# Kernel tuning notes

Hardware: AMD Instinct MI355X
Metric: run time of the kernel (lower is better)

The kernel has to match this reference:

```python
import jax, jax.numpy as jnp
from jax import lax

D_MODEL = 2048
BATCH = 1
SEQ = 16384
DEPTH = 1

HEAD_DIM = 128
ROPE_THETA = 10000.0
Q_BLOCK = 128
LN_EPS = 1e-5
DEEPNORM_ALPHA = (2 * DEPTH) ** 0.25
DEEPNORM_BETA = (8 * DEPTH) ** -0.25
FFN_HIDDEN = 256 * ((8 * D_MODEL // 3 + 255) // 256)

NSA_HEADS = 8
NSA_KV_GROUPS = 2
NSA_HPG = NSA_HEADS // NSA_KV_GROUPS
CMP_BLOCK = 32
CMP_STRIDE = 16
CMP_HIDDEN = 2 * HEAD_DIM
SEL_BLOCK = 64
SEL_TOPK = 16
WIN = 512

DIL_PATTERNS = ((128, 1), (512, 4), (2048, 16))
N_DIL = len(DIL_PATTERNS)
DIL_HPG = 4
DIL_HEADS = N_DIL * DIL_HPG

NSA_Q_W = NSA_HEADS * HEAD_DIM
NSA_KV_W = NSA_KV_GROUPS * HEAD_DIM
NSA_GATE_W = NSA_HEADS * 3
DIL_W = DIL_HEADS * HEAD_DIM
IN_SIZES = (NSA_Q_W, NSA_KV_W, NSA_KV_W, NSA_KV_W, NSA_KV_W, NSA_KV_W, NSA_KV_W, NSA_GATE_W,
            DIL_W, DIL_W, DIL_W, D_MODEL, D_MODEL)
IN_WIDTH = sum(IN_SIZES)
BRANCH_A_W = NSA_HEADS * HEAD_DIM
BRANCH_B_W = DIL_HPG * HEAD_DIM


def _layer_norm(x, g, b):
    xf = x.astype(jnp.float32)
    mu = jnp.mean(xf, -1, keepdims=True)
    var = jnp.mean(jnp.square(xf - mu), -1, keepdims=True)
    y = (xf - mu) * lax.rsqrt(var + LN_EPS) * g.astype(jnp.float32) + b.astype(jnp.float32)
    return y.astype(x.dtype)


def _swiglu(x, w_gate, w_up, w_down):
    return (jax.nn.silu(x @ w_gate) * (x @ w_up)) @ w_down


def _rope(x):
    s = x.shape[-2]
    inv = ROPE_THETA ** (-jnp.arange(0, HEAD_DIM, 2, dtype=jnp.float32) / HEAD_DIM)
    ang = jnp.arange(s, dtype=jnp.float32)[:, None] * inv[None, :]
    cos, sin = jnp.cos(ang), jnp.sin(ang)
    x1, x2 = jnp.split(x.astype(jnp.float32), 2, axis=-1)
    return jnp.concatenate([x1 * cos - x2 * sin, x2 * cos + x1 * sin], -1).astype(x.dtype)


def _masked_softmax(s, mask):
    s = jnp.where(mask, s, -jnp.inf)
    m = jnp.max(s, -1, keepdims=True)
    m = jnp.where(jnp.isfinite(m), m, 0.0)
    e = jnp.exp(s - m)
    d = jnp.sum(e, -1, keepdims=True)
    return e / jnp.where(d > 0, d, 1.0)


def _compress(t, pos, w1, w2):
    s = t.shape[2]
    n_cmp = (s - CMP_BLOCK) // CMP_STRIDE + 1
    idx = jnp.arange(n_cmp)[:, None] * CMP_STRIDE + jnp.arange(CMP_BLOCK)[None, :]
    blk = t[:, :, idx] + pos.astype(t.dtype)
    blk = blk.reshape(blk.shape[:3] + (CMP_BLOCK * HEAD_DIM,))
    return jax.nn.gelu(blk @ w1) @ w2


def _nsa(q, k_cmp, v_cmp, k_slc, v_slc, k_win, v_win, gate_logits,
         ck_pos, ck_w1, ck_w2, cv_pos, cv_w1, cv_w2):
    b, _, s, _ = q.shape
    G, HPG, dh = NSA_KV_GROUPS, NSA_HPG, HEAD_DIM
    scale = dh ** -0.5
    q_plain = q.reshape(b, G, HPG, s, dh)
    q_rot = _rope(q).reshape(b, G, HPG, s, dh)
    kc = _compress(k_cmp, ck_pos, ck_w1, ck_w2)
    vc = _compress(v_cmp, cv_pos, cv_w1, cv_w2)
    n_cmp = kc.shape[2]
    n_sel = s // SEL_BLOCK
    top = min(SEL_TOPK, n_sel)
    cmp_end = jnp.arange(n_cmp) * CMP_STRIDE + CMP_BLOCK - 1
    c0 = jnp.arange(n_cmp) * CMP_STRIDE
    s0 = jnp.arange(n_sel) * SEL_BLOCK
    overlap = jnp.clip(jnp.minimum(c0[:, None] + CMP_BLOCK, s0[None, :] + SEL_BLOCK)
                       - jnp.maximum(c0[:, None], s0[None, :]), 0)
    cmp_to_sel = overlap.astype(jnp.float32) / CMP_STRIDE
    ks = _rope(k_slc).reshape(b, G, n_sel, SEL_BLOCK, dh)
    vs = v_slc.reshape(b, G, n_sel, SEL_BLOCK, dh)
    pad = ((0, 0), (0, 0), (WIN, 0), (0, 0))
    kw = jnp.pad(_rope(k_win), pad)
    vw = jnp.pad(v_win, pad)
    gates = jax.nn.sigmoid(gate_logits.astype(jnp.float32)).reshape(b, s, G, HPG, 3).transpose(0, 2, 3, 1, 4)
    bi = jnp.arange(b)[:, None, None, None]
    gi = jnp.arange(G)[None, :, None, None]
    blk_id = jnp.arange(n_sel)

    def block(i):
        start = i * Q_BLOCK
        t = start + jnp.arange(Q_BLOCK)
        qc = lax.dynamic_slice_in_dim(q_plain, start, Q_BLOCK, axis=3)
        qr = lax.dynamic_slice_in_dim(q_rot, start, Q_BLOCK, axis=3)
        sc = jnp.einsum('bghqd,bgnd->bghqn', qc, kc).astype(jnp.float32) * scale
        pc = _masked_softmax(sc, cmp_end[None, :] <= t[:, None])
        o_cmp = jnp.einsum('bghqn,bgnd->bghqd', pc.astype(vc.dtype), vc)
        imp = jnp.einsum('bghqn,nj->bgqj', pc, cmp_to_sel)
        cur = t // SEL_BLOCK
        valid = blk_id[None, :] <= cur[:, None]
        forced = (blk_id[None, :] == 0) | (blk_id[None, :] == cur[:, None]) | (blk_id[None, :] == cur[:, None] - 1)
        imp = jnp.where(valid, jnp.where(forced, jnp.inf, imp), -jnp.inf)
        _, top_idx = lax.top_k(imp, top)
        k_sel = ks[bi, gi, top_idx].reshape(b, G, Q_BLOCK, top * SEL_BLOCK, dh)
        v_sel = vs[bi, gi, top_idx].reshape(b, G, Q_BLOCK, top * SEL_BLOCK, dh)
        kpos = (top_idx[..., None] * SEL_BLOCK + jnp.arange(SEL_BLOCK)).reshape(b, G, Q_BLOCK, top * SEL_BLOCK)
        sel_mask = kpos <= t[:, None]
        ssl = jnp.einsum('bghqd,bgqkd->bghqk', qr, k_sel).astype(jnp.float32) * scale
        ps = _masked_softmax(ssl, sel_mask[:, :, None])
        o_slc = jnp.einsum('bghqk,bgqkd->bghqd', ps.astype(v_sel.dtype), v_sel)
        kwb = lax.dynamic_slice_in_dim(kw, start, Q_BLOCK + WIN, axis=2)
        vwb = lax.dynamic_slice_in_dim(vw, start, Q_BLOCK + WIN, axis=2)
        wpos = start - WIN + jnp.arange(Q_BLOCK + WIN)
        wmask = (wpos[None, :] >= 0) & (wpos[None, :] <= t[:, None]) & (wpos[None, :] > t[:, None] - WIN)
        sw = jnp.einsum('bghqd,bgkd->bghqk', qr, kwb).astype(jnp.float32) * scale
        pw = _masked_softmax(sw, wmask)
        o_win = jnp.einsum('bghqk,bgkd->bghqd', pw.astype(vwb.dtype), vwb)
        g = lax.dynamic_slice_in_dim(gates, start, Q_BLOCK, axis=3)
        o = g[..., 0:1] * o_cmp + g[..., 1:2] * o_slc + g[..., 2:3] * o_win
        return o.astype(q.dtype)

    out = lax.map(block, jnp.arange(s // Q_BLOCK))
    return out.transpose(1, 0, 4, 2, 3, 5).reshape(b, s, NSA_HEADS * dh)


def _dilated(q, k, v):
    b, _, s, dh = q.shape
    scale = dh ** -0.5
    qg = q.reshape(b, N_DIL, DIL_HPG, s, dh)
    kg = k.reshape(b, N_DIL, DIL_HPG, s, dh)
    vg = v.reshape(b, N_DIL, DIL_HPG, s, dh)

    def block(i):
        start = i * Q_BLOCK
        t = start + jnp.arange(Q_BLOCK)
        qb = lax.dynamic_slice_in_dim(qg, start, Q_BLOCK, axis=3)
        outs, lses = [], []
        for gidx, (win, dil) in enumerate(DIL_PATTERNS):
            n_keys = win // dil + 1
            kpos = t[:, None] - dil * jnp.arange(n_keys)[None, :]
            idx = jnp.maximum(kpos, 0)
            kk = kg[:, gidx][:, :, idx]
            vv = vg[:, gidx][:, :, idx]
            sc = jnp.einsum('bhqd,bhqkd->bhqk', qb[:, gidx], kk).astype(jnp.float32) * scale
            sc = jnp.where(kpos >= 0, sc, -jnp.inf)
            lse = jax.nn.logsumexp(sc, axis=-1)
            p = jnp.exp(sc - lse[..., None])
            outs.append(jnp.einsum('bhqk,bhqkd->bhqd', p.astype(vv.dtype), vv).astype(jnp.float32))
            lses.append(lse)
        w = jax.nn.softmax(jnp.stack(lses), axis=0)
        o = jnp.sum(w[..., None] * jnp.stack(outs), axis=0)
        return o.astype(q.dtype)

    out = lax.map(block, jnp.arange(s // Q_BLOCK))
    return out.transpose(1, 0, 3, 2, 4).reshape(b, s, DIL_HPG * dh)


def _mixer(h, w_in, ck_pos, ck_w1, ck_w2, cv_pos, cv_w1, cv_w2, w_branch_a, w_branch_b, w_o):
    b, s, _ = h.shape
    proj = h @ w_in
    points, acc = [], 0
    for size in IN_SIZES[:-1]:
        acc += size
        points.append(acc)
    (q_a, kc, vc, ksl, vsl, kwn, vwn, g_nsa, q_b, k_b, v_b, g_a, g_b) = jnp.split(proj, points, axis=-1)

    def heads(t, n):
        return t.reshape(b, s, n, HEAD_DIM).transpose(0, 2, 1, 3)

    y_a = _nsa(heads(q_a, NSA_HEADS), heads(kc, NSA_KV_GROUPS), heads(vc, NSA_KV_GROUPS),
               heads(ksl, NSA_KV_GROUPS), heads(vsl, NSA_KV_GROUPS), heads(kwn, NSA_KV_GROUPS),
               heads(vwn, NSA_KV_GROUPS), g_nsa, ck_pos, ck_w1, ck_w2, cv_pos, cv_w1, cv_w2) @ w_branch_a
    y_b = _dilated(_rope(heads(q_b, DIL_HEADS)), _rope(heads(k_b, DIL_HEADS)), heads(v_b, DIL_HEADS)) @ w_branch_b
    merged = jax.nn.sigmoid(g_a) * y_a + jax.nn.sigmoid(g_b) * y_b
    return merged @ w_o


def setup_inputs(seed: int = 0) -> dict:
    key = jax.random.key(seed)
    ks = jax.random.split(key, 26)
    L = DEPTH

    def nrm(k, shape, scale):
        return jax.random.normal(k, shape, jnp.float32) * scale

    def gain(k):
        return 1.0 + nrm(k, (L, D_MODEL), 0.02)

    return {
        "x": nrm(ks[0], (BATCH, SEQ, D_MODEL), 1.0),
        "ffn1_w_gate": nrm(ks[1], (L, D_MODEL, FFN_HIDDEN), D_MODEL ** -0.5),
        "ffn1_w_up": nrm(ks[2], (L, D_MODEL, FFN_HIDDEN), D_MODEL ** -0.5),
        "ffn1_w_down": nrm(ks[3], (L, FFN_HIDDEN, D_MODEL), DEEPNORM_BETA * FFN_HIDDEN ** -0.5),
        "ln_ffn1_g": gain(ks[4]),
        "ln_ffn1_b": nrm(ks[5], (L, D_MODEL), 0.02),
        "w_in": nrm(ks[6], (L, D_MODEL, IN_WIDTH), D_MODEL ** -0.5),
        "cmp_k_pos": nrm(ks[7], (L, CMP_BLOCK, HEAD_DIM), 0.1),
        "cmp_k_w1": nrm(ks[8], (L, CMP_BLOCK * HEAD_DIM, CMP_HIDDEN), (CMP_BLOCK * HEAD_DIM) ** -0.5),
        "cmp_k_w2": nrm(ks[9], (L, CMP_HIDDEN, HEAD_DIM), CMP_HIDDEN ** -0.5),
        "cmp_v_pos": nrm(ks[10], (L, CMP_BLOCK, HEAD_DIM), 0.1),
        "cmp_v_w1": nrm(ks[11], (L, CMP_BLOCK * HEAD_DIM, CMP_HIDDEN), (CMP_BLOCK * HEAD_DIM) ** -0.5),
        "cmp_v_w2": nrm(ks[12], (L, CMP_HIDDEN, HEAD_DIM), CMP_HIDDEN ** -0.5),
        "w_branch_a": nrm(ks[13], (L, BRANCH_A_W, D_MODEL), BRANCH_A_W ** -0.5),
        "w_branch_b": nrm(ks[14], (L, BRANCH_B_W, D_MODEL), BRANCH_B_W ** -0.5),
        "w_o": nrm(ks[15], (L, D_MODEL, D_MODEL), DEEPNORM_BETA * D_MODEL ** -0.5),
        "ln_mix_g": gain(ks[16]),
        "ln_mix_b": nrm(ks[17], (L, D_MODEL), 0.02),
        "ffn2_w_gate": nrm(ks[18], (L, D_MODEL, FFN_HIDDEN), D_MODEL ** -0.5),
        "ffn2_w_up": nrm(ks[19], (L, D_MODEL, FFN_HIDDEN), D_MODEL ** -0.5),
        "ffn2_w_down": nrm(ks[20], (L, FFN_HIDDEN, D_MODEL), DEEPNORM_BETA * FFN_HIDDEN ** -0.5),
        "ln_ffn2_g": gain(ks[21]),
        "ln_ffn2_b": nrm(ks[22], (L, D_MODEL), 0.02),
    }
# ... rest of the reference not shown
```

## Files before the change

### kernel.hip

```cpp
#include <hip/hip_runtime.h>
#include <hip/hip_cooperative_groups.h>
#include <cstdio>
#include <cstdint>
#include <cmath>
namespace cg = cooperative_groups;

#define LAS __attribute__((address_space(3)))
typedef unsigned short bf16_t;
typedef short bf16x8 __attribute__((ext_vector_type(8)));
typedef short s16x4 __attribute__((ext_vector_type(4)));
typedef float f32x4 __attribute__((ext_vector_type(4)));
typedef float f32x2 __attribute__((ext_vector_type(2)));
typedef unsigned u32x4 __attribute__((ext_vector_type(4)));
typedef unsigned u32x2 __attribute__((ext_vector_type(2)));

constexpr int S = 16384, DM = 2048, FF = 5632, NGU = 2 * FF, NWIN = 11520, WIN_SRC = 11288, PLD = 3072, NOLD = 1536;
constexpr float ALPHA = 1.189207115002721f;
constexpr float LN_EPS = 1e-5f;
constexpr float SL2 = 0.08838834764831845f * 1.4426950408889634f;
constexpr int PC_QA = 0, PC_KC = 1024, PC_VC = 1280, PC_QB = 1536;
constexpr size_t MiB = 1u << 20;
constexpr size_t WS_WAB = 1 * MiB, WS_WO = 13 * MiB, WS_CW1K = 21 * MiB, WS_CW1V = 23 * MiB, WS_CW2K = 25 * MiB, WS_CW2V = 25 * MiB + 65536, WS_CBIAS = 25 * MiB + 131072;
constexpr size_t WS_KC = 26 * MiB, WS_VC = 26 * MiB + 524288, WS_GN = 27 * MiB, WS_ST1 = 28 * MiB, WS_ST2 = 28 * MiB + 131072;
constexpr size_t WS_HF = 32 * MiB, WS_HB = 160 * MiB, WS_BIG = 224 * MiB;
constexpr size_t WS_GU = WS_BIG, WS_DN = WS_BIG + 44 * MiB, WS_ACT = WS_BIG + 66 * MiB;
constexpr size_t WS_KBF = WS_BIG + 96 * MiB, WS_VBF = WS_BIG + 144 * MiB;
constexpr size_t WS_PROJ = WS_BIG, WS_KSLF = WS_BIG + 192 * MiB, WS_VSLF = WS_BIG + 200 * MiB, WS_KWNF = WS_BIG + 208 * MiB, WS_VWNF = WS_BIG + 216 * MiB, WS_ROPE = WS_BIG + 224 * MiB;
constexpr size_t WS_WIN = 466 * MiB, WS_NSAOUT = 466 * MiB, WS_END = 514 * MiB;

constexpr int VROW = 288, VBUF_BYTES = 32 * VROW;
constexpr int IMP_LD = 260;
constexpr int OUT_OFF = VBUF_BYTES + 4 * IMP_LD * 4 + 256 + 512;
constexpr int WAVE_LDS = OUT_OFF + 4096;
constexpr int LDS_BYTES = 147456;
static_assert(8 * WAVE_LDS + 16 <= LDS_BYTES && 131072 <= LDS_BYTES, "LDS map");

typedef __bf16 bf16x2_t __attribute__((ext_vector_type(2)));
__device__ __forceinline__ unsigned cvt_pk_bf16(float lo, float hi) { f32x2 v = {lo, hi}; bf16x2_t b = __builtin_convertvector(v, bf16x2_t); return __builtin_bit_cast(unsigned, b); }
__device__ __forceinline__ float bf2f(unsigned short b) { return __uint_as_float(((unsigned)b) << 16); }
__device__ __forceinline__ float bflo(unsigned w) { return __uint_as_float(w << 16); }
__device__ __forceinline__ float bfhi(unsigned w) { return __uint_as_float(w & 0xffff0000u); }
__device__ __forceinline__ float fsigmoid(float x) { return __builtin_amdgcn_rcpf(1.f + __expf(-x)); }
__device__ __forceinline__ float wave_sum(float v) {
#pragma unroll
    for (int o = 1; o < 64; o <<= 1) v += __shfl_xor(v, o);
    return v;
}
typedef long i64_t;
__device__ __forceinline__ u32x2 pack8_fp8(const f32x4 a, const f32x4 b) {
    unsigned lo = 0u, hi = 0u;
// ... 452 lines not shown
                             "ds_read_b64_tr_b16 %2, %8 offset:64\n\t"   "ds_read_b64_tr_b16 %3, %8 offset:96\n\t"
                             "ds_read_b64_tr_b16 %4, %8 offset:4608\n\t" "ds_read_b64_tr_b16 %5, %8 offset:4640\n\t"
                             "ds_read_b64_tr_b16 %6, %8 offset:4672\n\t" "ds_read_b64_tr_b16 %7, %8 offset:4704\n\t"
                             "s_waitcnt lgkmcnt(0)"
                             : "=&v"(a[0]), "=&v"(a[1]), "=&v"(a[2]), "=&v"(a[3]), "=&v"(a[4]), "=&v"(a[5]), "=&v"(a[6]), "=&v"(a[7])
                             : "v"(addr + 128 * hf) : "memory");
#pragma unroll
                for (int d4 = 0; d4 < 4; ++d4) { const int db = 4 * hf + d4;
                    bf16x8 af; af[0] = a[d4][0]; af[1] = a[d4][1]; af[2] = a[d4][2]; af[3] = a[d4][3]; af[4] = a[d4 + 4][0]; af[5] = a[d4 + 4][1]; af[6] = a[d4 + 4][2]; af[7] = a[d4 + 4][3];
                    st.o[db] = __builtin_amdgcn_mfma_f32_16x16x32_bf16(af, pf, st.o[db], 0, 0, 0); }
            }
        }
        dcur = dnext;
    }
}
template <int MODE, bool SLC, class Desc>
__device__ __forceinline__ void attn_run_frag(const bf16x8 (&qf)[4], const bf16_t* __restrict__ KF, const bf16_t* __restrict__ VF, const Desc& desc, int n,
                                              int lo_in, int hi, int qi, AState& st, int lane, LAS float* imp = nullptr) {
    if (n <= 0) return;
    const int kq = lane >> 4;
    bf16x8 kf[2][4];
    int dcur = desc(0);
    { const int pos0 = SLC ? (dcur & 0xfffff) : dcur; const bf16_t* kp = KF + ((size_t)(pos0 >> 4) * 256 + lane) * 8;
#pragma unroll
      for (int T = 0; T < 2; ++T)
#pragma unroll
          for (int s2 = 0; s2 < 4; ++s2) kf[T][s2] = *(const bf16x8*)(kp + (T * 4 + s2) * 512); }
#pragma unroll 1
    for (int i = 0; i < n; ++i) {
        const int pos0 = SLC ? (dcur & 0xfffff) : dcur;
        const int lo = SLC ? ((((dcur >> 20) == qi) | ((dcur >> 20) == 4)) ? 0 : (1 << 30)) : lo_in;
        bf16x8 vf[8];
        if (MODE != 1) { const bf16_t* vp = VF + ((size_t)(pos0 >> 5) * 512 + lane) * 8;
#pragma unroll
          for (int db = 0; db < 8; ++db) vf[db] = *(const bf16x8*)(vp + db * 512); }
        f32x4 sa[2] = {(f32x4){0.f, 0.f, 0.f, 0.f}, (f32x4){0.f, 0.f, 0.f, 0.f}};
#pragma unroll
        for (int T = 0; T < 2; ++T)
#pragma unroll
            for (int s2 = 0; s2 < 4; ++s2) sa[T] = __builtin_amdgcn_mfma_f32_16x16x32_bf16(kf[T][s2], qf[s2], sa[T], 0, 0, 0);
        const int dnext = desc(i + 1 < n ? i + 1 : i);
        { const int pn = SLC ? (dnext & 0xfffff) : dnext; const bf16_t* kp = KF + ((size_t)(pn >> 4) * 256 + lane) * 8;
#pragma unroll
          for (int T = 0; T < 2; ++T)
#pragma unroll
              for (int s2 = 0; s2 < 4; ++s2) kf[T][s2] = *(const bf16x8*)(kp + (T * 4 + s2) * 512); }
        float sc[8]; bool vd[8]; float mx = -1e30f;
#pragma unroll
        for (int T = 0; T < 2; ++T)
#pragma unroll
            for (int r = 0; r < 4; ++r) { const int p = pos0 + 16 * T + 4 * kq + r; const bool v = (p >= lo) & (p <= hi); const float x = sa[T][r] * SL2;
                sc[4 * T + r] = x; vd[4 * T + r] = v; mx = v ? fmaxf(mx, x) : mx; }
        float p[8];
        if (MODE == 2) {
            const int l16 = lane & 15;
#pragma unroll
            for (int j = 0; j < 8; ++j) p[j] = vd[j] ? __builtin_amdgcn_exp2f(sc[j] - st.m) * st.l : 0.f;
#pragma unroll
            for (int T = 0; T < 2; ++T) {
                float x = 2.f * (p[4 * T] + p[4 * T + 1] + p[4 * T + 2]) + p[4 * T + 3], y = p[4 * T + 3];
                x += __shfl_xor(x, 1); x += __shfl_xor(x, 2); y += __shfl_xor(y, 1); y += __shfl_xor(y, 2);
                if ((l16 & 3) == 0) { const int a = (pos0 >> 2) + 4 * T + kq; LAS float* ip = imp + (l16 >> 2) * IMP_LD + a;
                    ip[0] += x;
                    asm volatile("s_waitcnt lgkmcnt(0)" ::: "memory");
                    ip[1] += y; }
                asm volatile("s_waitcnt lgkmcnt(0)" ::: "memory");
            }
        } else {
            if (__builtin_amdgcn_ballot_w64(mx > st.m + 40.f) != 0ull) {
                mx = fmaxf(mx, __shfl_xor(mx, 16)); mx = fmaxf(mx, __shfl_xor(mx, 32));
                const float mn = fmaxf(st.m, mx), alpha = __builtin_amdgcn_exp2f(st.m - mn); st.m = mn; st.l *= alpha;
                if (MODE == 0) {
#pragma unroll
                    for (int j = 0; j < 8; ++j) st.o[j] = st.o[j] * alpha;
                }
            }
            float ps = 0.f;
#pragma unroll
            for (int j = 0; j < 8; ++j) { p[j] = vd[j] ? __builtin_amdgcn_exp2f(sc[j] - st.m) : 0.f; ps += p[j]; }
            st.l += ps;
        }
        if (MODE != 1) {
            u32x4 pw; pw.x = cvt_pk_bf16(p[0], p[1]); pw.y = cvt_pk_bf16(p[2], p[3]); pw.z = cvt_pk_bf16(p[4], p[5]); pw.w = cvt_pk_bf16(p[6], p[7]);
            const bf16x8 pf = __builtin_bit_cast(bf16x8, pw);
#pragma unroll
            for (int db = 0; db < 8; ++db) st.o[db] = __builtin_amdgcn_mfma_f32_16x16x32_bf16(vf[db], pf, st.o[db], 0, 0, 0);
        }
        dcur = dnext;
    }
}
template <bool SLC, class Desc>
__device__ __forceinline__ void attn_run_frag8(const i64_t (&qf)[4], const unsigned char* __restrict__ KF, const unsigned char* __restrict__ VF, const Desc& desc, int n,
                                               int lo_in, int hi, int qi, AState& st, int lane) {
    if (n <= 0) return;
    const int kq = lane >> 4;
    i64_t kf[2][4];
    int dcur = desc(0);
    { const int pos0 = SLC ? (dcur & 0xfffff) : dcur; const unsigned char* kp = KF + ((size_t)(pos0 >> 4) * 256 + lane) * 8;
#pragma unroll
      for (int T = 0; T < 2; ++T)
#pragma unroll
          for (int s2 = 0; s2 < 4; ++s2) kf[T][s2] = *(const i64_t*)(kp + (T * 4 + s2) * 512); }
#pragma unroll 1
    for (int i = 0; i < n; ++i) {
        const int pos0 = SLC ? (dcur & 0xfffff) : dcur;
        const int lo = SLC ? ((((dcur >> 20) == qi) | ((dcur >> 20) == 4)) ? 0 : (1 << 30)) : lo_in;
        i64_t vf[8];
        { const unsigned char* vp = VF + ((size_t)(pos0 >> 5) * 512 + lane) * 8;
#pragma unroll
          for (int db = 0; db < 8; ++db) vf[db] = *(const i64_t*)(vp + db * 512); }
        f32x4 sa[2] = {(f32x4){0.f, 0.f, 0.f, 0.f}, (f32x4){0.f, 0.f, 0.f, 0.f}};
#pragma unroll
        for (int T = 0; T < 2; ++T)
#pragma unroll
            for (int s2 = 0; s2 < 4; ++s2) sa[T] = __builtin_amdgcn_mfma_f32_16x16x32_fp8_fp8(kf[T][s2], qf[s2], sa[T], 0, 0, 0);
        const int dnext = desc(i + 1 < n ? i + 1 : i);
        { const int pn = SLC ? (dnext & 0xfffff) : dnext; const unsigned char* kp = KF + ((size_t)(pn >> 4) * 256 + lane) * 8;
#pragma unroll
          for (int T = 0; T < 2; ++T)
#pragma unroll
              for (int s2 = 0; s2 < 4; ++s2) kf[T][s2] = *(const i64_t*)(kp + (T * 4 + s2) * 512); }
        float sc[8]; bool vd[8]; float mx = -1e30f;
#pragma unroll
        for (int T = 0; T < 2; ++T)
#pragma unroll
            for (int r = 0; r < 4; ++r) { const int p = pos0 + 16 * T + 4 * kq + r; const bool v = (p >= lo) & (p <= hi); const float x = sa[T][r] * SL2;
                sc[4 * T + r] = x; vd[4 * T + r] = v; mx = v ? fmaxf(mx, x) : mx; }
        if (__builtin_amdgcn_ballot_w64(mx > st.m + 4.f) != 0ull) {
            mx = fmaxf(mx, __shfl_xor(mx, 16)); mx = fmaxf(mx, __shfl_xor(mx, 32));
            const float mn = fmaxf(st.m, mx), alpha = __builtin_amdgcn_exp2f(st.m - mn); st.m = mn; st.l *= alpha;
#pragma unroll
            for (int j = 0; j < 8; ++j) st.o[j] = st.o[j] * alpha;
        }
        f32x4 pa, pb; float ps = 0.f;
#pragma unroll
        for (int j = 0; j < 4; ++j) { pa[j] = vd[j] ? __builtin_amdgcn_exp2f(sc[j] - st.m + 4.f) : 0.f; pb[j] = vd[4 + j] ? __builtin_amdgcn_exp2f(sc[4 + j] - st.m + 4.f) : 0.f; ps += pa[j] + pb[j]; }
        st.l += ps;
        const u32x2 pw = pack8_fp8(pa, pb);
        const i64_t pf = __builtin_bit_cast(i64_t, pw);
#pragma unroll
        for (int db = 0; db < 8; ++db) st.o[db] = __builtin_amdgcn_mfma_f32_16x16x32_fp8_fp8(vf[db], pf, st.o[db], 0, 0, 0);
        dcur = dnext;
    }
}
__device__ __forceinline__ float quad_total(float v) { v += __shfl_xor(v, 16); v += __shfl_xor(v, 32); return v; }

__device__ __forceinline__ void dilated_unit(int unit, const bf16_t* proj, const bf16_t* kbf, bf16_t* nsaout, int lane) {
    const int l16 = lane & 15, kq = lane >> 4;
    const int hg = unit & 3, r16 = (unit >> 2) & 15, ut = unit >> 6;
    const int t0 = r16 + 256 * ut, tc = t0 + 16 * l16;
    const bf16_t* vbf = kbf + ((size_t)24 << 20);
    AState st; astate_init(st);
#pragma unroll 1
    for (int pt = 0; pt < 3; ++pt) {
        const int sh = 2 * pt, head = 4 * pt + hg;
        const bf16_t* qrow = proj + (size_t)tc * PLD + PC_QB + head * 128 + 8 * kq;
        bf16x8 qf[4];
// ... 108 lines not shown
        for (int o = 1; o < 64; o <<= 1)
#pragma unroll
            for (int q = 0; q < 4; ++q) { const unsigned other = (unsigned)__shfl_xor((int)mx[q], o); mx[q] = other > mx[q] ? other : mx[q]; }
#pragma unroll
        for (int q = 0; q < 4; ++q) {
#pragma unroll
            for (int i = 0; i < 4; ++i) if (key[q][i] == mx[q]) key[q][i] = 0u;
            if (lane == 0) sel[q * 16 + r] = mx[q] ? (int)(255u - (mx[q] & 255u)) : -1;
        }
    }
    asm volatile("s_waitcnt lgkmcnt(0)" ::: "memory");
    i64_t q8[4];
#pragma unroll
    for (int s2 = 0; s2 < 4; ++s2) { f32x4 a, b;
#pragma unroll
        for (int j = 0; j < 4; ++j) { a[j] = bf2f((unsigned short)qf[s2][j]); b[j] = bf2f((unsigned short)qf[s2][4 + j]); }
        q8[s2] = __builtin_bit_cast(i64_t, pack8_fp8(a, b)); }
    LAS int* list = (LAS int*)(wl + VBUF_BYTES + 4 * IMP_LD * 4 + 256);
    int nslc;
    { const int b = sel[lane], q = lane >> 4, cur0 = t0 >> 6;
      const bool forced = (b == 0) | (b == cur0) | (b == cur0 - 1);
      const bool valid = (b >= 0) & !(forced & (q > 0)); const unsigned long long mask = __ballot(valid);
      const int idx = __popcll(mask & ((1ull << lane) - 1ull)); nslc = 2 * __popcll(mask);
      if (valid) { const int qc = forced ? 4 : q; list[2 * idx] = (64 * b) | (qc << 20); list[2 * idx + 1] = (64 * b + 32) | (qc << 20); } }
    asm volatile("s_waitcnt lgkmcnt(0)" ::: "memory");
    astate_init(st);
    { auto desc = [&](int i) { return __builtin_amdgcn_readfirstlane(list[i]); };
      unsigned long long goff = (unsigned long long)g * S * 128; asm volatile("" : "+s"(goff));
      attn_run_frag8<true>(q8, (const unsigned char*)kslf + goff, (const unsigned char*)kslf + ((size_t)8 << 20) + goff, desc, nslc, 0, tc, qi, st, lane); }
    { const float g1 = bf2f(gn[(size_t)tc * 32 + head * 3 + 1]); const float lt = quad_total(st.l), inv = (lt > 0.f ? 1.f / lt : 0.f) * g1;
#pragma unroll
        for (int i = 0; i < 8; ++i) { const f32x4 o = st.o[i] * inv; u32x2 w = outl[64 * i]; w.x = cvt_pk_bf16(bflo(w.x) + o[0], bfhi(w.x) + o[1]); w.y = cvt_pk_bf16(bflo(w.y) + o[2], bfhi(w.y) + o[3]); outl[64 * i] = w; } }
    astate_init(st);
    { const int lo = tc - 511 < 0 ? 0 : tc - 511; const int first = t0 < 511 ? 0 : (t0 - 511) >> 5, last = (t0 + 3) >> 5;
      auto desc = [&](int i) { return 32 * (first + i); };
      unsigned long long goff = (unsigned long long)g * S * 128; asm volatile("" : "+s"(goff));
      attn_run_frag8<false>(q8, (const unsigned char*)kslf + ((size_t)16 << 20) + goff, (const unsigned char*)kslf + ((size_t)24 << 20) + goff, desc, last - first + 1, lo, tc, 0, st, lane); }
    { const float g2 = bf2f(gn[(size_t)tc * 32 + head * 3 + 2]); const float lt = quad_total(st.l), inv = (lt > 0.f ? 1.f / lt : 0.f) * g2;
#pragma unroll
        for (int i = 0; i < 8; ++i) { const f32x4 o = st.o[i] * inv; u32x2 w = outl[64 * i]; w.x = cvt_pk_bf16(bflo(w.x) + o[0], bfhi(w.x) + o[1]); w.y = cvt_pk_bf16(bflo(w.y) + o[2], bfhi(w.y) + o[3]); outl[64 * i] = w; } }
    bf16_t* op = nsaout + (size_t)tc * NOLD + head * 128 + 4 * kq;
#pragma unroll
    for (int db = 0; db < 8; ++db) *(u32x2*)(op + 16 * db) = outl[64 * db];
}


#define XB_TMO      128
#define XB_XCNT(j)  (256  + 64 * (j))
#define XB_XSUB(j)  (1280 + 64 * (j))
#define XB_XGEN(j)  (2304 + 64 * (j))
#define XB_TOP      3328
#define XB_TOPGEN   3392
#define XCD_BAR_WORDS 3456
#define XB_SPIN_CAP (1u << 18)
__device__ __forceinline__ unsigned xb_ld(unsigned* p)              { return __hip_atomic_load(p, __ATOMIC_RELAXED, __HIP_MEMORY_SCOPE_AGENT); }
__device__ __forceinline__ unsigned xb_add(unsigned* p, unsigned v) { return __hip_atomic_fetch_add(p, v, __ATOMIC_RELAXED, __HIP_MEMORY_SCOPE_AGENT); }
__device__ __forceinline__ unsigned xb_xcc_id() { return (unsigned)__builtin_amdgcn_s_getreg((3 << 11) | 20) & 0xFu; }
#define XB_SPIN(cond, bar) do { unsigned _sp = 0; while (cond) { __builtin_amdgcn_s_sleep(1); \
    if ((++_sp & 255u) == 0u) { if (xb_ld(&(bar)[XB_TMO])) break; if (_sp > XB_SPIN_CAP) { atomicAdd(&(bar)[XB_TMO], 1u); break; } } } } while (0)
struct XcdBarrier { unsigned* bar; unsigned x; volatile LAS unsigned* st; };
__device__ __forceinline__ XcdBarrier xcd_barrier_post(unsigned* bar, volatile LAS unsigned* st) {
    XcdBarrier b; b.bar = bar; b.x = xb_xcc_id(); b.st = st;
    if (threadIdx.x == 0) (void)xb_add(&bar[XB_XCNT(b.x)], 1u);
    return b;
}
__device__ __forceinline__ void xcd_barrier_complete(unsigned* bar, unsigned x, unsigned& nloc, unsigned& nx) {
    const unsigned G = gridDim.x * gridDim.y * gridDim.z;
    unsigned sum, cnt, mine, sp = 0u;
    for (;;) {
        sum = 0u; cnt = 0u; mine = 0u;
#pragma unroll
        for (unsigned j = 0; j < 16; ++j) { const unsigned c = xb_ld(&bar[XB_XCNT(j)]); sum += c; cnt += (c > 0u) ? 1u : 0u; mine = (j == x) ? c : mine; }
        if (sum == G) break;
        __builtin_amdgcn_s_sleep(1);
        if ((++sp & 255u) == 0u) { if (xb_ld(&bar[XB_TMO])) break; if (sp > XB_SPIN_CAP) { atomicAdd(&bar[XB_TMO], 1u); break; } }
    }
    nloc = mine > 0u ? mine : 1u; nx = cnt > 0u ? cnt : 1u;
}
// ... 62 lines not shown
#define KWNF ((bf16_t*)(ws + WS_KWNF))
#define VWNF ((bf16_t*)(ws + WS_VWNF))
#define RCOS ((float*)(ws + WS_ROPE))
#define RSIN ((float*)(ws + WS_ROPE) + (size_t)S * 64)
#define WINT ((bf16_t*)(ws + WS_WIN))
#define NSAOUT ((bf16_t*)(ws + WS_NSAOUT))
#define SIGG ((bf16_t*)P.out)
    pg8::StaticOrder SO;
#define CG_SYNC() do { asm volatile("s_waitcnt vmcnt(0) lgkmcnt(0)" ::: "memory"); grid.sync(); \
        if (__builtin_amdgcn_readfirstlane(threadIdx.x >> 6) == 0) { __builtin_amdgcn_fence(__ATOMIC_ACQUIRE, "agent"); asm volatile("s_waitcnt vmcnt(0)" ::: "memory"); } \
        __syncthreads(); } while (0)
    volatile LAS unsigned* xst = (volatile LAS unsigned*)(lds + 8 * WAVE_LDS);
    if (threadIdx.x < 2) xst[threadIdx.x] = 0u;
    __syncthreads();
    const XcdBarrier xbar = xcd_barrier_post((unsigned*)P.ws, xst);
#define GRID_SYNC() do { asm volatile("s_waitcnt vmcnt(0) lgkmcnt(0)" ::: "memory"); unsigned zz_ = 0u; asm volatile("" : "+v"(zz_)); \
        xcd_barrier(xbar, wave_s * 64 + (int)__builtin_amdgcn_mbcnt_hi(~0u, __builtin_amdgcn_mbcnt_lo(~0u, zz_))); } while (0)

    { PHASE_WS;
        conv_ffn(P.in[1], P.in[2], P.in[3], GU, DN, scr, gw, ngw, lane);
        for (int it = gw; it < 32 * 360; it += ngw) { const int kb = it / 360, nb = it % 360, dr = nb * 32; const int sc = win_src_col(dr);
            tr_item(P.in[6], WIN_SRC, kb * 64, sc < 0 ? 0 : sc, sc < 0 ? 0 : (dr == 11264 ? 24 : 32), WINT, DM, dr, kb * 64, scr, lane); }
        for (int it = gw; it < 16 * 64; it += ngw) { const int kb = it / 64, nb = it % 64; tr_item(P.in[13], DM, kb * 64, nb * 32, 32, WAB, 1024, nb * 32, kb * 64, scr, lane); }
        for (int it = gw; it < 8 * 64; it += ngw) { const int kb = it / 64, nb = it % 64; tr_item(P.in[14], DM, kb * 64, nb * 32, 32, WAB + (size_t)DM * 1024, 512, nb * 32, kb * 64, scr, lane); }
        for (int it = gw; it < 32 * 64; it += ngw) { const int kb = it / 64, nb = it % 64; tr_item(P.in[15], DM, kb * 64, nb * 32, 32, WO, DM, nb * 32, kb * 64, scr, lane); }
        for (int it = gw; it < 2 * 64 * 8; it += ngw) { const int w = it / 512, r = it % 512, kb = r / 8, nb = r % 8; tr_item<true>(w ? P.in[11] : P.in[8], 256, kb * 64, nb * 32, 32, w ? CW1V : CW1K, 4096, nb * 32, kb * 64, scr, lane); }
        for (int it = gw; it < 2 * 4 * 4; it += ngw) { const int w = it / 16, r = it % 16, kb = r / 4, nb = r % 4; tr_item(w ? P.in[12] : P.in[9], 128, kb * 64, nb * 32, 32, w ? CW2V : CW2K, 256, nb * 32, kb * 64, scr, lane); }
        { const float* x = P.in[0];
            for (size_t i = gtid; i < (size_t)S * DM / 8; i += gthreads) { const f32x4 a = *(const f32x4*)(x + 8 * i), b = *(const f32x4*)(x + 8 * i + 4); *(u32x4*)(HB + 8 * i) = pack8(a, b); } }
        for (int o = gw; o < 512; o += ngw) { const int w = o >> 8, c = o & 255; const float* pos = w ? P.in[10] : P.in[7]; const float* w1 = w ? P.in[11] : P.in[8];
// ... 1 lines not shown
            s = wave_sum(s); if (lane == 0) CBIAS[o] = s; }
    }
    CG_SYNC();
    { PHASE_WS; pg8::Gemm g{HB, GU, S, NGU, DM, DM, DM}; SO.init(S, NGU, G, (int)blockIdx.x); EpiSwiglu E{ACT}; pg8::gemm_phase(lds, g, SO, E, tid); }
    GRID_SYNC();
    { PHASE_WS; pg8::Gemm g{ACT, DN, S, DM, FF, FF, FF}; SO.init(S, DM, G, (int)blockIdx.x); EpiResF32 E{P.in[0], HF, ALPHA, 0.5f}; pg8::gemm_phase(lds, g, SO, E, tid); }
    GRID_SYNC();
    { PHASE_WS;
        ln_rows(HF, nullptr, HB, P.in[4], P.in[5], gw, ngw, lane, ST1);
        for (size_t i = gtid; i < (size_t)S * 64; i += gthreads) { const int t = (int)(i >> 6), j = (int)(i & 63); const float ang = (float)t * P.inv_freq[j]; RCOS[i] = cosf(ang); RSIN[i] = sinf(ang); }
    }
    GRID_SYNC();
    { PHASE_WS; pg8::Gemm g{HB, WINT, S, NWIN, DM, DM, DM}; SO.init(S, NWIN, G, (int)blockIdx.x); EpiWin E{PROJ, SIGG, GN, RCOS, KSLF, KBF}; pg8::gemm_phase(lds, g, SO, E, tid); }
    GRID_SYNC();
    { PHASE_WS;
        if (wave == 0) { for (int u = blockIdx.x; u < 256; u += G) { const int kv = u >> 7; compress_unit(u, PROJ, kv ? CW1V : CW1K, kv ? CW2V : CW2K, CBIAS + 256 * kv, kv ? VC : KC, wl, lane); } }
        else { for (int u = blockIdx.x * 7 + (wave - 1); u < 4096; u += G * 7) dilated_unit(u, PROJ, KBF, NSAOUT, lane); }
    }
    GRID_SYNC();
    { PHASE_WS;
      if ((G & 7) == 0) {
          const int bx = blockIdx.x, x = bx & 7, g = x & 1, wj = ((bx >> 3) * 4 + (x >> 1)) * 8 + wave, nwj = (G >> 1) * 8;
          for (int tb = wj; tb < 4096; tb += nwj) nsa_unit(2 * tb + g, PROJ, KC, VC, GN, RCOS, RSIN, KSLF, VSLF, KWNF, VWNF, NSAOUT, wl, lane);
      } else { for (int u = gw; u < 8192; u += ngw) nsa_unit(u, PROJ, KC, VC, GN, RCOS, RSIN, KSLF, VSLF, KWNF, VWNF, NSAOUT, wl, lane); } }
    GRID_SYNC();
    { PHASE_WS; SO.init(S, DM, G, (int)blockIdx.x);
      { pg8::Gemm g{NSAOUT, WAB, S, DM, 1024, NOLD, 1024}; EpiGate<true> E{SIGG, HB}; pg8::gemm_phase(lds, g, SO, E, tid); }
      { pg8::Gemm g{NSAOUT + 1024, WAB + (size_t)DM * 1024, S, DM, 512, NOLD, 512}; EpiGate<false> E{SIGG + 2048, HB}; pg8::gemm_phase(lds, g, SO, E, tid); } }
    GRID_SYNC();
    { PHASE_WS; pg8::Gemm g{HB, WO, S, DM, DM, DM, DM}; SO.init(S, DM, G, (int)blockIdx.x); EpiResLnF32 E{HF, ST1, P.in[4], P.in[5], HF, ALPHA, 1.0f}; pg8::gemm_phase(lds, g, SO, E, tid); }
    GRID_SYNC();
    { PHASE_WS;
        ln_rows(HF, nullptr, HB, P.in[16], P.in[17], gw, ngw, lane, ST2);
        conv_ffn(P.in[18], P.in[19], P.in[20], GU, DN, scr, gw, ngw, lane);
    }
    GRID_SYNC();
    { PHASE_WS; pg8::Gemm g{HB, GU, S, NGU, DM, DM, DM}; SO.init(S, NGU, G, (int)blockIdx.x); EpiSwiglu E{ACT}; pg8::gemm_phase(lds, g, SO, E, tid); }
// ... 27 lines not shown
```

Measured before the change: 4.205 ms.

## Double-buffer FP8 attention fragments, skip masks on full blocks, remap work by XCD

The FP8 fragment attention walk now prefetches the next step's K and V fragments into a second buffer while the current one is computed. A flag bit in each descriptor marks fully in-range blocks, and those take a path with no per-element masking. The softmax scale is folded into the query before FP8 quantisation. The bf16 path also prefetches V. Blocks obtain a virtual id from the per-XCD barrier counter, and the dilated and NSA phases use it to place related work on the same XCD for L2 locality. The cost is extra registers and a dependency on the barrier counter layout.

Result: no change. 4.181 ms (-0.6%).

```diff
diff --git a/kernel.hip b/kernel.hip
--- a/kernel.hip
+++ b/kernel.hip
@@ -33,7 +33,7 @@
 constexpr int OUT_OFF = VBUF_BYTES + 4 * IMP_LD * 4 + 256 + 512;
 constexpr int WAVE_LDS = OUT_OFF + 4096;
 constexpr int LDS_BYTES = 147456;
-static_assert(8 * WAVE_LDS + 16 <= LDS_BYTES && 131072 <= LDS_BYTES, "LDS map");
+static_assert(8 * WAVE_LDS + 32 <= LDS_BYTES && 131072 <= LDS_BYTES, "LDS map");
 
 typedef __bf16 bf16x2_t __attribute__((ext_vector_type(2)));
 __device__ __forceinline__ unsigned cvt_pk_bf16(float lo, float hi) { f32x2 v = {lo, hi}; bf16x2_t b = __builtin_convertvector(v, bf16x2_t); return __builtin_bit_cast(unsigned, b); }
@@ -516,133 +516,168 @@
         dcur = dnext;
     }
 }
+struct FragV { bf16x8 v[8]; };
+__device__ __forceinline__ void load_fk(bf16x8 (&k)[2][4], const bf16_t* __restrict__ KF, int pos0, int lane) {
+    const bf16_t* kp = KF + ((size_t)(pos0 >> 4) * 256 + lane) * 8;
+#pragma unroll
+    for (int T = 0; T < 2; ++T)
+#pragma unroll
+        for (int s2 = 0; s2 < 4; ++s2) k[T][s2] = *(const bf16x8*)(kp + (T * 4 + s2) * 512);
+}
+__device__ __forceinline__ void load_fv(FragV& f, const bf16_t* __restrict__ VF, int pos0, int lane) {
+    const bf16_t* vp = VF + ((size_t)(pos0 >> 5) * 512 + lane) * 8;
+#pragma unroll
+    for (int db = 0; db < 8; ++db) f.v[db] = *(const bf16x8*)(vp + db * 512);
+}
+template <int MODE>
+__device__ __forceinline__ void step_fragb(const bf16x8 (&qf)[4], bf16x8 (&kf)[2][4], FragV& cur, const bf16_t* __restrict__ KF, const bf16_t* __restrict__ VF,
+                                           int pos0, int pnext, int lo, int hi, AState& st, int lane, LAS float* imp) {
+    const int kq = lane >> 4;
+    f32x4 sa[2] = {(f32x4){0.f, 0.f, 0.f, 0.f}, (f32x4){0.f, 0.f, 0.f, 0.f}};
+#pragma unroll
+    for (int T = 0; T < 2; ++T)
+#pragma unroll
+        for (int s2 = 0; s2 < 4; ++s2) sa[T] = __builtin_amdgcn_mfma_f32_16x16x32_bf16(kf[T][s2], qf[s2], sa[T], 0, 0, 0);
+    load_fk(kf, KF, pnext, lane);
+    float sc[8]; bool vd[8]; float mx = -1e30f;
+#pragma unroll
+    for (int T = 0; T < 2; ++T)
+#pragma unroll
+        for (int r = 0; r < 4; ++r) { const int p = pos0 + 16 * T + 4 * kq + r; const bool v = (p >= lo) & (p <= hi); const float x = sa[T][r] * SL2;
+            sc[4 * T + r] = x; vd[4 * T + r] = v; mx = v ? fmaxf(mx, x) : mx; }
+    float p[8];
+    if (MODE == 2) {
+        const int l16 = lane & 15;
+#pragma unroll
+        for (int j = 0; j < 8; ++j) p[j] = vd[j] ? __builtin_amdgcn_exp2f(sc[j] - st.m) * st.l : 0.f;
+#pragma unroll
+        for (int T = 0; T < 2; ++T) {
+            float x = 2.f * (p[4 * T] + p[4 * T + 1] + p[4 * T + 2]) + p[4 * T + 3], y = p[4 * T + 3];
+            x += __shfl_xor(x, 1); x += __shfl_xor(x, 2); y += __shfl_xor(y, 1); y += __shfl_xor(y, 2);
+            if ((l16 & 3) == 0) { const int a = (pos0 >> 2) + 4 * T + kq; LAS float* ip = imp + (l16 >> 2) * IMP_LD + a;
+                ip[0] += x;
+                asm volatile("s_waitcnt lgkmcnt(0)" ::: "memory");
+                ip[1] += y; }
+            asm volatile("s_waitcnt lgkmcnt(0)" ::: "memory");
+        }
+    } else {
+        if (__builtin_amdgcn_ballot_w64(mx > st.m + 40.f) != 0ull) {
+            mx = fmaxf(mx, __shfl_xor(mx, 16)); mx = fmaxf(mx, __shfl_xor(mx, 32));
+            const float mn = fmaxf(st.m, mx), alpha = __builtin_amdgcn_exp2f(st.m - mn); st.m = mn; st.l *= alpha;
+            if (MODE == 0) {
+#pragma unroll
+                for (int j = 0; j < 8; ++j) st.o[j] = st.o[j] * alpha;
+            }
+        }
+        float ps = 0.f;
+#pragma unroll
+        for (int j = 0; j < 8; ++j) { p[j] = vd[j] ? __builtin_amdgcn_exp2f(sc[j] - st.m) : 0.f; ps += p[j]; }
+        st.l += ps;
+    }
+    if (MODE != 1) {
+        u32x4 pw; pw.x = cvt_pk_bf16(p[0], p[1]); pw.y = cvt_pk_bf16(p[2], p[3]); pw.z = cvt_pk_bf16(p[4], p[5]); pw.w = cvt_pk_bf16(p[6], p[7]);
+        const bf16x8 pf = __builtin_bit_cast(bf16x8, pw);
+#pragma unroll
+        for (int db = 0; db < 8; ++db) st.o[db] = __builtin_amdgcn_mfma_f32_16x16x32_bf16(cur.v[db], pf, st.o[db], 0, 0, 0);
+        load_fv(cur, VF, pnext, lane);
+    }
+}
 template <int MODE, bool SLC, class Desc>
 __device__ __forceinline__ void attn_run_frag(const bf16x8 (&qf)[4], const bf16_t* __restrict__ KF, const bf16_t* __restrict__ VF, const Desc& desc, int n,
                                               int lo_in, int hi, int qi, AState& st, int lane, LAS float* imp = nullptr) {
+    static_assert(!SLC, "the bf16 fragment walk is used without per-step query selection");
     if (n <= 0) return;
-    const int kq = lane >> 4;
-    bf16x8 kf[2][4];
-    int dcur = desc(0);
-    { const int pos0 = SLC ? (dcur & 0xfffff) : dcur; const bf16_t* kp = KF + ((size_t)(pos0 >> 4) * 256 + lane) * 8;
-#pragma unroll
-      for (int T = 0; T < 2; ++T)
-#pragma unroll
-          for (int s2 = 0; s2 < 4; ++s2) kf[T][s2] = *(const bf16x8*)(kp + (T * 4 + s2) * 512); }
+    bf16x8 kf[2][4]; FragV va;
+    int d0 = desc(0);
+    load_fk(kf, KF, d0, lane);
+    if (MODE != 1) load_fv(va, VF, d0, lane);
 #pragma unroll 1
     for (int i = 0; i < n; ++i) {
-        const int pos0 = SLC ? (dcur & 0xfffff) : dcur;
-        const int lo = SLC ? ((((dcur >> 20) == qi) | ((dcur >> 20) == 4)) ? 0 : (1 << 30)) : lo_in;
-        bf16x8 vf[8];
-        if (MODE != 1) { const bf16_t* vp = VF + ((size_t)(pos0 >> 5) * 512 + lane) * 8;
-#pragma unroll
-          for (int db = 0; db < 8; ++db) vf[db] = *(const bf16x8*)(vp + db * 512); }
-        f32x4 sa[2] = {(f32x4){0.f, 0.f, 0.f, 0.f}, (f32x4){0.f, 0.f, 0.f, 0.f}};
+        const int d1 = desc(i + 1 < n ? i + 1 : i);
+        step_fragb<MODE>(qf, kf, va, KF, VF, d0, d1, lo_in, hi, st, lane, imp);
+        d0 = d1;
+    }
+}
+struct Frag8 { i64_t k[2][4]; i64_t v[8]; };
+__device__ __forceinline__ void load_frag8(Frag8& f, const unsigned char* __restrict__ KF, const unsigned char* __restrict__ VF, int pos0, int lane) {
+    const unsigned char* kp = KF + ((size_t)(pos0 >> 4) * 256 + lane) * 8; const unsigned char* vp = VF + ((size_t)(pos0 >> 5) * 512 + lane) * 8;
+#pragma unroll
+    for (int T = 0; T < 2; ++T)
+#pragma unroll
+        for (int s2 = 0; s2 < 4; ++s2) f.k[T][s2] = *(const i64_t*)(kp + (T * 4 + s2) * 512);
+#pragma unroll
+    for (int db = 0; db < 8; ++db) f.v[db] = *(const i64_t*)(vp + db * 512);
+}
+template <bool SLC, bool NOMASK>
+__device__ __forceinline__ void step_frag8(const i64_t (&qf)[4], const Frag8& cur, Frag8& nxt, const unsigned char* __restrict__ KF, const unsigned char* __restrict__ VF,
+                                           int dcur, int dnext, int lo_in, int hi, int qi, AState& st, int lane) {
+    const int kq = lane >> 4;
+    const int pos0 = SLC ? (dcur & 0xfffff) : dcur;
+    const int lo = SLC ? ((((dcur >> 20) == qi) | ((dcur >> 20) == 4)) ? 0 : (1 << 30)) : lo_in;
+    load_frag8(nxt, KF, VF, SLC ? (dnext & 0xfffff) : dnext, lane);
+    f32x4 sa[2] = {(f32x4){0.f, 0.f, 0.f, 0.f}, (f32x4){0.f, 0.f, 0.f, 0.f}};
+#pragma unroll
+    for (int T = 0; T < 2; ++T)
+#pragma unroll
+        for (int s2 = 0; s2 < 4; ++s2) sa[T] = __builtin_amdgcn_mfma_f32_16x16x32_fp8_fp8(cur.k[T][s2], qf[s2], sa[T], 0, 0, 0);
+    float sc[8]; bool vd[8]; float mx = -1e30f;
+    const bool act = lo == 0 || !SLC;
+    if (NOMASK) {
+#pragma unroll
+        for (int j = 0; j < 8; ++j) { sc[j] = sa[j >> 2][j & 3]; vd[j] = act; }
+        mx = fmaxf(fmaxf(fmaxf(sc[0], sc[1]), fmaxf(sc[2], sc[3])), fmaxf(fmaxf(sc[4], sc[5]), fmaxf(sc[6], sc[7])));
+        mx = act ? mx : -1e30f;
+    } else {
 #pragma unroll
         for (int T = 0; T < 2; ++T)
 #pragma unroll
-            for (int s2 = 0; s2 < 4; ++s2) sa[T] = __builtin_amdgcn_mfma_f32_16x16x32_bf16(kf[T][s2], qf[s2], sa[T], 0, 0, 0);
-        const int dnext = desc(i + 1 < n ? i + 1 : i);
-        { const int pn = SLC ? (dnext & 0xfffff) : dnext; const bf16_t* kp = KF + ((size_t)(pn >> 4) * 256 + lane) * 8;
-#pragma unroll
-          for (int T = 0; T < 2; ++T)
-#pragma unroll
-              for (int s2 = 0; s2 < 4; ++s2) kf[T][s2] = *(const bf16x8*)(kp + (T * 4 + s2) * 512); }
-        float sc[8]; bool vd[8]; float mx = -1e30f;
-#pragma unroll
-        for (int T = 0; T < 2; ++T)
-#pragma unroll
-            for (int r = 0; r < 4; ++r) { const int p = pos0 + 16 * T + 4 * kq + r; const bool v = (p >= lo) & (p <= hi); const float x = sa[T][r] * SL2;
+            for (int r = 0; r < 4; ++r) { const int p = pos0 + 16 * T + 4 * kq + r; const bool v = (p >= lo) & (p <= hi); const float x = sa[T][r];
                 sc[4 * T + r] = x; vd[4 * T + r] = v; mx = v ? fmaxf(mx, x) : mx; }
-        float p[8];
-        if (MODE == 2) {
-            const int l16 = lane & 15;
-#pragma unroll
-            for (int j = 0; j < 8; ++j) p[j] = vd[j] ? __builtin_amdgcn_exp2f(sc[j] - st.m) * st.l : 0.f;
-#pragma unroll
-            for (int T = 0; T < 2; ++T) {
-                float x = 2.f * (p[4 * T] + p[4 * T + 1] + p[4 * T + 2]) + p[4 * T + 3], y = p[4 * T + 3];
-                x += __shfl_xor(x, 1); x += __shfl_xor(x, 2); y += __shfl_xor(y, 1); y += __shfl_xor(y, 2);
-                if ((l16 & 3) == 0) { const int a = (pos0 >> 2) + 4 * T + kq; LAS float* ip = imp + (l16 >> 2) * IMP_LD + a;
-                    ip[0] += x;
-                    asm volatile("s_waitcnt lgkmcnt(0)" ::: "memory");
-                    ip[1] += y; }
-                asm volatile("s_waitcnt lgkmcnt(0)" ::: "memory");
-            }
-        } else {
-            if (__builtin_amdgcn_ballot_w64(mx > st.m + 40.f) != 0ull) {
-                mx = fmaxf(mx, __shfl_xor(mx, 16)); mx = fmaxf(mx, __shfl_xor(mx, 32));
-                const float mn = fmaxf(st.m, mx), alpha = __builtin_amdgcn_exp2f(st.m - mn); st.m = mn; st.l *= alpha;
-                if (MODE == 0) {
-#pragma unroll
-                    for (int j = 0; j < 8; ++j) st.o[j] = st.o[j] * alpha;
-                }
-            }
-            float ps = 0.f;
-#pragma unroll
-            for (int j = 0; j < 8; ++j) { p[j] = vd[j] ? __builtin_amdgcn_exp2f(sc[j] - st.m) : 0.f; ps += p[j]; }
-            st.l += ps;
+    }
+    if (__builtin_amdgcn_ballot_w64(mx > st.m + 4.f) != 0ull) {
+        mx = fmaxf(mx, __shfl_xor(mx, 16)); mx = fmaxf(mx, __shfl_xor(mx, 32));
+        const float mn = fmaxf(st.m, mx), alpha = __builtin_amdgcn_exp2f(st.m - mn); st.m = mn; st.l *= alpha;
+#pragma unroll
+        for (int j = 0; j < 8; ++j) st.o[j] = st.o[j] * alpha;
+    }
+    f32x4 pa, pb; float ps = 0.f;
+    const float mref = st.m - 4.f;
+    if (NOMASK) {
+#pragma unroll
+        for (int j = 0; j < 4; ++j) { pa[j] = __builtin_amdgcn_exp2f(sc[j] - mref); pb[j] = __builtin_amdgcn_exp2f(sc[4 + j] - mref); }
+        if (SLC) {
+#pragma unroll
+            for (int j = 0; j < 4; ++j) { pa[j] = act ? pa[j] : 0.f; pb[j] = act ? pb[j] : 0.f; }
         }
-        if (MODE != 1) {
-            u32x4 pw; pw.x = cvt_pk_bf16(p[0], p[1]); pw.y = cvt_pk_bf16(p[2], p[3]); pw.z = cvt_pk_bf16(p[4], p[5]); pw.w = cvt_pk_bf16(p[6], p[7]);
-            const bf16x8 pf = __builtin_bit_cast(bf16x8, pw);
-#pragma unroll
-            for (int db = 0; db < 8; ++db) st.o[db] = __builtin_amdgcn_mfma_f32_16x16x32_bf16(vf[db], pf, st.o[db], 0, 0, 0);
-        }
-        dcur = dnext;
-    }
+#pragma unroll
+        for (int j = 0; j < 4; ++j) ps += pa[j] + pb[j];
+    } else {
+#pragma unroll
+        for (int j = 0; j < 4; ++j) { pa[j] = vd[j] ? __builtin_amdgcn_exp2f(sc[j] - mref) : 0.f; pb[j] = vd[4 + j] ? __builtin_amdgcn_exp2f(sc[4 + j] - mref) : 0.f; ps += pa[j] + pb[j]; }
+    }
+    st.l += ps;
+    const u32x2 pw = pack8_fp8(pa, pb);
+    const i64_t pf = __builtin_bit_cast(i64_t, pw);
+#pragma unroll
+    for (int db = 0; db < 8; ++db) st.o[db] = __builtin_amdgcn_mfma_f32_16x16x32_fp8_fp8(cur.v[db], pf, st.o[db], 0, 0, 0);
 }
 template <bool SLC, class Desc>
 __device__ __forceinline__ void attn_run_frag8(const i64_t (&qf)[4], const unsigned char* __restrict__ KF, const unsigned char* __restrict__ VF, const Desc& desc, int n,
                                                int lo_in, int hi, int qi, AState& st, int lane) {
     if (n <= 0) return;
-    const int kq = lane >> 4;
-    i64_t kf[2][4];
-    int dcur = desc(0);
-    { const int pos0 = SLC ? (dcur & 0xfffff) : dcur; const unsigned char* kp = KF + ((size_t)(pos0 >> 4) * 256 + lane) * 8;
-#pragma unroll
-      for (int T = 0; T < 2; ++T)
-#pragma unroll
-          for (int s2 = 0; s2 < 4; ++s2) kf[T][s2] = *(const i64_t*)(kp + (T * 4 + s2) * 512); }
+    Frag8 fa, fb;
+    int d0 = desc(0);
+    load_frag8(fa, KF, VF, SLC ? (d0 & 0xfffff) : (d0 & ~(1 << 30)), lane);
 #pragma unroll 1
-    for (int i = 0; i < n; ++i) {
-        const int pos0 = SLC ? (dcur & 0xfffff) : dcur;
-        const int lo = SLC ? ((((dcur >> 20) == qi) | ((dcur >> 20) == 4)) ? 0 : (1 << 30)) : lo_in;
-        i64_t vf[8];
-        { const unsigned char* vp = VF + ((size_t)(pos0 >> 5) * 512 + lane) * 8;
-#pragma unroll
-          for (int db = 0; db < 8; ++db) vf[db] = *(const i64_t*)(vp + db * 512); }
-        f32x4 sa[2] = {(f32x4){0.f, 0.f, 0.f, 0.f}, (f32x4){0.f, 0.f, 0.f, 0.f}};
-#pragma unroll
-        for (int T = 0; T < 2; ++T)
-#pragma unroll
-            for (int s2 = 0; s2 < 4; ++s2) sa[T] = __builtin_amdgcn_mfma_f32_16x16x32_fp8_fp8(kf[T][s2], qf[s2], sa[T], 0, 0, 0);
-        const int dnext = desc(i + 1 < n ? i + 1 : i);
-        { const int pn = SLC ? (dnext & 0xfffff) : dnext; const unsigned char* kp = KF + ((size_t)(pn >> 4) * 256 + lane) * 8;
-#pragma unroll
-          for (int T = 0; T < 2; ++T)
-#pragma unroll
-              for (int s2 = 0; s2 < 4; ++s2) kf[T][s2] = *(const i64_t*)(kp + (T * 4 + s2) * 512); }
-        float sc[8]; bool vd[8]; float mx = -1e30f;
-#pragma unroll
-        for (int T = 0; T < 2; ++T)
-#pragma unroll
-            for (int r = 0; r < 4; ++r) { const int p = pos0 + 16 * T + 4 * kq + r; const bool v = (p >= lo) & (p <= hi); const float x = sa[T][r] * SL2;
-                sc[4 * T + r] = x; vd[4 * T + r] = v; mx = v ? fmaxf(mx, x) : mx; }
-        if (__builtin_amdgcn_ballot_w64(mx > st.m + 4.f) != 0ull) {
-            mx = fmaxf(mx, __shfl_xor(mx, 16)); mx = fmaxf(mx, __shfl_xor(mx, 32));
-            const float mn = fmaxf(st.m, mx), alpha = __builtin_amdgcn_exp2f(st.m - mn); st.m = mn; st.l *= alpha;
-#pragma unroll
-            for (int j = 0; j < 8; ++j) st.o[j] = st.o[j] * alpha;
-        }
-        f32x4 pa, pb; float ps = 0.f;
-#pragma unroll
-        for (int j = 0; j < 4; ++j) { pa[j] = vd[j] ? __builtin_amdgcn_exp2f(sc[j] - st.m + 4.f) : 0.f; pb[j] = vd[4 + j] ? __builtin_amdgcn_exp2f(sc[4 + j] - st.m + 4.f) : 0.f; ps += pa[j] + pb[j]; }
-        st.l += ps;
-        const u32x2 pw = pack8_fp8(pa, pb);
-        const i64_t pf = __builtin_bit_cast(i64_t, pw);
-#pragma unroll
-        for (int db = 0; db < 8; ++db) st.o[db] = __builtin_amdgcn_mfma_f32_16x16x32_fp8_fp8(vf[db], pf, st.o[db], 0, 0, 0);
-        dcur = dnext;
+    for (int i = 0; i < n; i += 2) {
+        const int d1 = desc(i + 1 < n ? i + 1 : i);
+        if (d0 & (1 << 30)) step_frag8<SLC, true>(qf, fa, fb, KF, VF, d0 & ~(1 << 30), d1 & ~(1 << 30), lo_in, hi, qi, st, lane);
+        else step_frag8<SLC, false>(qf, fa, fb, KF, VF, d0, d1 & ~(1 << 30), lo_in, hi, qi, st, lane);
+        if (i + 1 >= n) break;
+        const int d2 = desc(i + 2 < n ? i + 2 : i + 1);
+        if (d1 & (1 << 30)) step_frag8<SLC, true>(qf, fb, fa, KF, VF, d1 & ~(1 << 30), d2 & ~(1 << 30), lo_in, hi, qi, st, lane);
+        else step_frag8<SLC, false>(qf, fb, fa, KF, VF, d1, d2 & ~(1 << 30), lo_in, hi, qi, st, lane);
+        d0 = d2;
     }
 }
 __device__ __forceinline__ float quad_total(float v) { v += __shfl_xor(v, 16); v += __shfl_xor(v, 32); return v; }
@@ -781,7 +816,7 @@
 #pragma unroll
     for (int s2 = 0; s2 < 4; ++s2) { f32x4 a, b;
 #pragma unroll
-        for (int j = 0; j < 4; ++j) { a[j] = bf2f((unsigned short)qf[s2][j]); b[j] = bf2f((unsigned short)qf[s2][4 + j]); }
+        for (int j = 0; j < 4; ++j) { a[j] = bf2f((unsigned short)qf[s2][j]) * SL2; b[j] = bf2f((unsigned short)qf[s2][4 + j]) * SL2; }
         q8[s2] = __builtin_bit_cast(i64_t, pack8_fp8(a, b)); }
     LAS int* list = (LAS int*)(wl + VBUF_BYTES + 4 * IMP_LD * 4 + 256);
     int nslc;
@@ -789,7 +824,8 @@
       const bool forced = (b == 0) | (b == cur0) | (b == cur0 - 1);
       const bool valid = (b >= 0) & !(forced & (q > 0)); const unsigned long long mask = __ballot(valid);
       const int idx = __popcll(mask & ((1ull << lane) - 1ull)); nslc = 2 * __popcll(mask);
-      if (valid) { const int qc = forced ? 4 : q; list[2 * idx] = (64 * b) | (qc << 20); list[2 * idx + 1] = (64 * b + 32) | (qc << 20); } }
+      if (valid) { const int qc = (forced ? 4 : q) | (b < cur0 ? (1 << 10) : 0);
+                   list[2 * idx] = (64 * b) | (qc << 20); list[2 * idx + 1] = (64 * b + 32) | (qc << 20); } }
     asm volatile("s_waitcnt lgkmcnt(0)" ::: "memory");
     astate_init(st);
     { auto desc = [&](int i) { return __builtin_amdgcn_readfirstlane(list[i]); };
@@ -800,7 +836,7 @@
         for (int i = 0; i < 8; ++i) { const f32x4 o = st.o[i] * inv; u32x2 w = outl[64 * i]; w.x = cvt_pk_bf16(bflo(w.x) + o[0], bfhi(w.x) + o[1]); w.y = cvt_pk_bf16(bflo(w.y) + o[2], bfhi(w.y) + o[3]); outl[64 * i] = w; } }
     astate_init(st);
     { const int lo = tc - 511 < 0 ? 0 : tc - 511; const int first = t0 < 511 ? 0 : (t0 - 511) >> 5, last = (t0 + 3) >> 5;
-      auto desc = [&](int i) { return 32 * (first + i); };
+      auto desc = [&](int i) { const int p0 = 32 * (first + i); return p0 | ((p0 >= t0 + 3 - 511 && p0 + 31 <= t0) ? (1 << 30) : 0); };
       unsigned long long goff = (unsigned long long)g * S * 128; asm volatile("" : "+s"(goff));
       attn_run_frag8<false>(q8, (const unsigned char*)kslf + ((size_t)16 << 20) + goff, (const unsigned char*)kslf + ((size_t)24 << 20) + goff, desc, last - first + 1, lo, tc, 0, st, lane); }
     { const float g2 = bf2f(gn[(size_t)tc * 32 + head * 3 + 2]); const float lt = quad_total(st.l), inv = (lt > 0.f ? 1.f / lt : 0.f) * g2;
@@ -828,7 +864,7 @@
 struct XcdBarrier { unsigned* bar; unsigned x; volatile LAS unsigned* st; };
 __device__ __forceinline__ XcdBarrier xcd_barrier_post(unsigned* bar, volatile LAS unsigned* st) {
     XcdBarrier b; b.bar = bar; b.x = xb_xcc_id(); b.st = st;
-    if (threadIdx.x == 0) (void)xb_add(&bar[XB_XCNT(b.x)], 1u);
+    if (threadIdx.x == 0) st[2] = xb_add(&bar[XB_XCNT(b.x)], 1u);
     return b;
 }
 __device__ __forceinline__ void xcd_barrier_complete(unsigned* bar, unsigned x, unsigned& nloc, unsigned& nx) {
@@ -921,6 +957,8 @@
     if (threadIdx.x < 2) xst[threadIdx.x] = 0u;
     __syncthreads();
     const XcdBarrier xbar = xcd_barrier_post((unsigned*)P.ws, xst);
+    __syncthreads();
+    const int vbid = (int)(xst[2] * 8u + xbar.x);
 #define GRID_SYNC() do { asm volatile("s_waitcnt vmcnt(0) lgkmcnt(0)" ::: "memory"); unsigned zz_ = 0u; asm volatile("" : "+v"(zz_)); \
         xcd_barrier(xbar, wave_s * 64 + (int)__builtin_amdgcn_mbcnt_hi(~0u, __builtin_amdgcn_mbcnt_lo(~0u, zz_))); } while (0)
 
@@ -952,13 +990,26 @@
     { PHASE_WS; pg8::Gemm g{HB, WINT, S, NWIN, DM, DM, DM}; SO.init(S, NWIN, G, (int)blockIdx.x); EpiWin E{PROJ, SIGG, GN, RCOS, KSLF, KBF}; pg8::gemm_phase(lds, g, SO, E, tid); }
     GRID_SYNC();
     { PHASE_WS;
+      int vb = (int)blockIdx.x;
+      { bool ok = true; unsigned* cen = (unsigned*)P.ws;
+#pragma unroll
+        for (int j = 0; j < 8; ++j) ok &= (xb_ld(&cen[XB_XCNT(j)]) * 8u == (unsigned)G);
+        if (ok) vb = vbid; }
         if (wave == 0) { for (int u = blockIdx.x; u < 256; u += G) { const int kv = u >> 7; compress_unit(u, PROJ, kv ? CW1V : CW1K, kv ? CW2V : CW2K, CBIAS + 256 * kv, kv ? VC : KC, wl, lane); } }
-        else { for (int u = blockIdx.x * 7 + (wave - 1); u < 4096; u += G * 7) dilated_unit(u, PROJ, KBF, NSAOUT, lane); }
+        else if ((G & 7) == 0) {
+            const int x = vb & 7, lw = (vb >> 3) * 7 + (wave - 1), nlw = (G >> 3) * 7;
+            for (int j = lw; j < 512; j += nlw) dilated_unit(64 * (x + 8 * (j >> 6)) + (j & 63), PROJ, KBF, NSAOUT, lane);
+        } else { for (int u = blockIdx.x * 7 + (wave - 1); u < 4096; u += G * 7) dilated_unit(u, PROJ, KBF, NSAOUT, lane); }
     }
     GRID_SYNC();
     { PHASE_WS;
+      int vb = (int)blockIdx.x;
+      { bool ok = true; unsigned* cen = (unsigned*)P.ws;
+#pragma unroll
+        for (int j = 0; j < 8; ++j) ok &= (xb_ld(&cen[XB_XCNT(j)]) * 8u == (unsigned)G);
+        if (ok) vb = vbid; }
       if ((G & 7) == 0) {
-          const int bx = blockIdx.x, x = bx & 7, g = x & 1, wj = ((bx >> 3) * 4 + (x >> 1)) * 8 + wave, nwj = (G >> 1) * 8;
+          const int bx = vb, x = bx & 7, g = x & 1, wj = ((bx >> 3) * 4 + (x >> 1)) * 8 + wave, nwj = (G >> 1) * 8;
           for (int tb = wj; tb < 4096; tb += nwj) nsa_unit(2 * tb + g, PROJ, KC, VC, GN, RCOS, RSIN, KSLF, VSLF, KWNF, VWNF, NSAOUT, wl, lane);
       } else { for (int u = gw; u < 8192; u += ngw) nsa_unit(u, PROJ, KC, VC, GN, RCOS, RSIN, KSLF, VSLF, KWNF, VWNF, NSAOUT, wl, lane); } }
     GRID_SYNC();
```
